# Kernel optimization log

Measured on AMD Instinct MI355X. Metric: run time of the kernel, lower is better.

## Reference

```python
"""Hybrid decoder trunk: DEPTH layers of a Griffin-style gated parallel mixer block
(LongNet dilated sliding-window attention + HGRN2 gated linear recurrence), wrapped
in a Conformer-style macaron pair of half-step SwiGLU FFNs, with a per-layer
cross-attention sub-layer into a fixed memory, and a final RMSNorm.

Inputs:
  x          (BATCH, SEQ, D_MODEL) float32   residual stream
  mem        (BATCH, N_MEM, D_MODEL) float32 memory tokens
  positions  (BATCH, SEQ) int32              token positions for rotary
  weights    stacked over layers with a leading DEPTH axis
Output:
  (BATCH, SEQ, D_MODEL) float32
"""
import jax, jax.numpy as jnp
from jax import lax

D_MODEL = 1024
BATCH = 4
SEQ = 4096
DEPTH = 2

N_MEM = 256
ATT_GROUPS = ((128, 1), (512, 4), (2048, 16))
N_ATT_GROUPS = len(ATT_GROUPS)
ATT_HEADS = 4
ATT_HEAD_DIM = 128
ATT_WIDTH = ATT_HEADS * ATT_HEAD_DIM
Q_BLOCK = 128
HGRN_EXPAND = 128
HGRN_WIDTH = D_MODEL
HGRN_HEADS = HGRN_WIDTH // HGRN_EXPAND
HGRN_CHUNK = 64
D_FF = 2816
X_HEADS = 4
X_HEAD_DIM = D_MODEL // X_HEADS
ROPE_THETA = 10000.0
EPS = 1e-6
IN_SIZES = (N_ATT_GROUPS * ATT_WIDTH,) * 3 + (HGRN_WIDTH,) * 4 + (D_MODEL,) * 2
N_IN = sum(IN_SIZES)


def rms_norm(x, g):
    xf = x.astype(jnp.float32)
    y = xf * lax.rsqrt(jnp.mean(xf * xf, axis=-1, keepdims=True) + EPS)
    return (y * g.astype(jnp.float32)).astype(x.dtype)


def swiglu(h, w_gu, w_down):
    gate, up = jnp.split(h @ w_gu, 2, axis=-1)
    return (jax.nn.silu(gate) * up) @ w_down


def rope_tables(positions, dim, dtype):
    inv_freq = ROPE_THETA ** (-jnp.arange(0, dim, 2, dtype=jnp.float32) / dim)
    ang = positions.astype(jnp.float32)[..., None] * inv_freq
    cos = jnp.cos(ang)[:, :, None, None, :].astype(dtype)
    sin = jnp.sin(ang)[:, :, None, None, :].astype(dtype)
    return cos, sin


def apply_rope(x, cos, sin):
    x1, x2 = jnp.split(x, 2, axis=-1)
    return jnp.concatenate([x1 * cos - x2 * sin, x2 * cos + x1 * sin], axis=-1)


def dilated_attention(q, k, v):
    """Causal LongNet-style mixture of dilations.
    q,k,v: (B,T,G,H,dh). Group g query at t attends keys t - j*d_g, j=0..window_g/d_g
    (gathered by stride). Head slot h of all groups is merged by weighting each group's
    output with its softmax denominator (i.e. a joint softmax over the union of keys).
    Returns (B,T,H*dh)."""
    B, T, G, H, dh = q.shape
    n_blk = T // Q_BLOCK
    scale = dh ** -0.5
    k_groups = [k[:, :, gi] for gi in range(G)]
    v_groups = [v[:, :, gi] for gi in range(G)]

    def block(b):
        t0 = b * Q_BLOCK
        tq = t0 + jnp.arange(Q_BLOCK)
        q_blk = lax.dynamic_slice_in_dim(q, t0, Q_BLOCK, axis=1)
        outs, lses = [], []
        for gi, (window, dil) in enumerate(ATT_GROUPS):
            j = jnp.arange(window // dil + 1)
            idx = tq[:, None] - dil * j[None, :]
            valid = idx >= 0
            idx = jnp.maximum(idx, 0)
            k_sel = k_groups[gi][:, idx]
            v_sel = v_groups[gi][:, idx]
            s = jnp.einsum('bqhd,bqjhd->bqhj', q_blk[:, :, gi], k_sel,
                           preferred_element_type=jnp.float32) * scale
            s = jnp.where(valid[None, :, None, :], s, -jnp.inf)
            m = jnp.max(s, axis=-1, keepdims=True)
            p = jnp.exp(s - m)
            den = jnp.sum(p, axis=-1)
            o = jnp.einsum('bqhj,bqjhd->bqhd', p, v_sel.astype(jnp.float32)) / den[..., None]
            outs.append(o)
            lses.append(m[..., 0] + jnp.log(den))
        w = jax.nn.softmax(jnp.stack(lses, axis=-1), axis=-1)
        o = jnp.einsum('bqhgd,bqhg->bqhd', jnp.stack(outs, axis=-2), w)
        return o.astype(q.dtype)

    o = lax.map(block, jnp.arange(n_blk))
    return o.transpose(1, 0, 2, 3, 4).reshape(B, T, H * dh)


def hgrn2_recurrence(q, f_logit, i, lb):
    """HGRN2 chunkwise: f = lb + (1-lb)*sigmoid(f_logit), S_t = diag(f_t) S_{t-1} + (1-f_t) i_t^T,
    o_t = S_t^T q_t. q,f_logit,i: (B,T,H,N); lb: (H*N,). Returns (B,T,H,N) float32."""
    B, T, H, N = q.shape
    C = HGRN_CHUNK
    NC = T // C
    lb = lb.reshape(H, N).astype(jnp.float32)
    f = lb + (1.0 - lb) * jax.nn.sigmoid(f_logit.astype(jnp.float32))
    g = jnp.log(f)
    k = 1.0 - f
    qs = q.astype(jnp.float32) * (N ** -0.5)

    def to_chunks(a):
        return a.reshape(B, NC, C, H, a.shape[-1]).transpose(1, 0, 3, 2, 4)

    causal = jnp.tril(jnp.ones((C, C), dtype=bool))

    def step(S, inp):
        qc, kc, vc, gc = inp
        b = jnp.cumsum(gc, axis=2)
        diff = b[:, :, :, None, :] - b[:, :, None, :, :]
        decay = jnp.exp(jnp.where(causal[:, :, None], diff, -jnp.inf))
        A = jnp.einsum('bhtn,bhsn,bhtsn->bhts', qc, kc, decay)
        o = (jnp.einsum('bhts,bhsv->bhtv', A, vc)
             + jnp.einsum('bhtn,bhnv->bhtv', qc * jnp.exp(b), S))
        b_last = b[:, :, -1:, :]
        S = (jnp.exp(b_last[:, :, 0, :])[..., None] * S
             + jnp.einsum('bhsn,bhsv->bhnv', kc * jnp.exp(b_last - b), vc))
        return S, o

    S0 = jnp.zeros((B, H, N, i.shape[-1]), jnp.float32)
    _, o = lax.scan(step, S0, (to_chunks(qs), to_chunks(k),
                               to_chunks(i.astype(jnp.float32)), to_chunks(g)))
    return o.transpose(1, 0, 3, 2, 4).reshape(B, T, H, -1)


def cross_attention(h, mem_n, wq, wkv, wo):
    B, T, _ = h.shape
    M = mem_n.shape[1]
    q = (h @ wq).reshape(B, T, X_HEADS, X_HEAD_DIM)
    k, v = jnp.split(mem_n @ wkv, 2, axis=-1)
    k = k.reshape(B, M, X_HEADS, X_HEAD_DIM)
    v = v.reshape(B, M, X_HEADS, X_HEAD_DIM)
    s = jnp.einsum('bthd,bmhd->bhtm', q, k, preferred_element_type=jnp.float32) * (X_HEAD_DIM ** -0.5)
    p = jax.nn.softmax(s, axis=-1)
    o = jnp.einsum('bhtm,bmhd->bthd', p, v.astype(jnp.float32)).astype(h.dtype)
    return o.reshape(B, T, X_HEADS * X_HEAD_DIM) @ wo


def setup_inputs(seed: int = 0) -> dict:
    key = jax.random.key(seed)
    ks = iter(jax.random.split(key, 32))
    f32 = jnp.float32

    def w(shape, fan_in):
        return jax.random.normal(next(ks), shape, f32) * (fan_in ** -0.5)

    def gain(shape):
        return 1.0 + 0.02 * jax.random.normal(next(ks), shape, f32)

    L = DEPTH
    return {
        "x": jax.random.normal(next(ks), (BATCH, SEQ, D_MODEL), f32),
        "mem": jax.random.normal(next(ks), (BATCH, N_MEM, D_MODEL), f32),
        "positions": jnp.broadcast_to(jnp.arange(SEQ, dtype=jnp.int32), (BATCH, SEQ)),
        "ffn1_norm": gain((L, D_MODEL)),
        "ffn1_w_gu": w((L, D_MODEL, 2 * D_FF), D_MODEL),
        "ffn1_w_down": w((L, D_FF, D_MODEL), D_FF),
        "mix_norm": gain((L, D_MODEL)),
        "w_in": w((L, D_MODEL, N_IN), D_MODEL),
        "hgrn_lower_bounds": 0.1 * jax.random.normal(next(ks), (L, HGRN_WIDTH), f32),
        "hgrn_head_norm": gain((L, HGRN_WIDTH)),
        "w_att_branch": w((L, ATT_WIDTH, D_MODEL), ATT_WIDTH),
        "w_hgrn_branch": w((L, HGRN_WIDTH, D_MODEL), HGRN_WIDTH),
        "w_mix_out": w((L, D_MODEL, D_MODEL), D_MODEL),
        "xattn_norm": gain((L, D_MODEL)),
        "mem_norm": gain((L, D_MODEL)),
        "xattn_wq": w((L, D_MODEL, X_HEADS * X_HEAD_DIM), D_MODEL),
        "xattn_wkv": w((L, D_MODEL, 2 * X_HEADS * X_HEAD_DIM), D_MODEL),
        "xattn_wo": w((L, X_HEADS * X_HEAD_DIM, D_MODEL), X_HEADS * X_HEAD_DIM),
        "ffn2_norm": gain((L, D_MODEL)),
        "ffn2_w_gu": w((L, D_MODEL, 2 * D_FF), D_MODEL),
        "ffn2_w_down": w((L, D_FF, D_MODEL), D_FF),
        "final_norm": gain((D_MODEL,)),
    }


def reference(x, mem, positions, ffn1_norm, ffn1_w_gu, ffn1_w_down, mix_norm, w_in,
              hgrn_lower_bounds, hgrn_head_norm, w_att_branch, w_hgrn_branch, w_mix_out,
              xattn_norm, mem_norm, xattn_wq, xattn_wkv, xattn_wo,
              ffn2_norm, ffn2_w_gu, ffn2_w_down, final_norm):
    B, T, _ = x.shape
    cos, sin = rope_tables(positions, ATT_HEAD_DIM, x.dtype)
    lb_p = jax.nn.softmax(hgrn_lower_bounds.astype(jnp.float32), axis=0)
    lb_all = jnp.cumsum(lb_p, axis=0) - lb_p[0]
    split_at = [sum(IN_SIZES[:n]) for n in range(1, len(IN_SIZES))]

    for l in range(DEPTH):
        x = x + 0.5 * swiglu(rms_norm(x, ffn1_norm[l]), ffn1_w_gu[l], ffn1_w_down[l])

        h = rms_norm(x, mix_norm[l])
        z = h @ w_in[l]
        q_a, k_a, v_a, q_b, f_b, i_b, og_b, gate_a, gate_b = jnp.split(z, split_at, axis=-1)
        att_shape = (B, T, N_ATT_GROUPS, ATT_HEADS, ATT_HEAD_DIM)
        q_a = apply_rope(q_a.reshape(att_shape), cos, sin)
        k_a = apply_rope(k_a.reshape(att_shape), cos, sin)
        v_a = v_a.reshape(att_shape)
        y_a = dilated_attention(q_a, k_a, v_a) @ w_att_branch[l]

        hg_shape = (B, T, HGRN_HEADS, HGRN_EXPAND)
        o_b = hgrn2_recurrence(q_b.reshape(hg_shape), f_b.reshape(hg_shape),
                               i_b.reshape(hg_shape), lb_all[l])
        o_b = rms_norm(o_b, hgrn_head_norm[l].reshape(HGRN_HEADS, HGRN_EXPAND))
        o_b = o_b.reshape(B, T, HGRN_WIDTH).astype(x.dtype) * jax.nn.silu(og_b)
        y_b = o_b @ w_hgrn_branch[l]

        merged = jax.nn.sigmoid(gate_a) * y_a + jax.nn.sigmoid(gate_b) * y_b
        x = x + merged @ w_mix_out[l]

        x = x + cross_attention(rms_norm(x, xattn_norm[l]), rms_norm(mem, mem_norm[l]),
                                xattn_wq[l], xattn_wkv[l], xattn_wo[l])

        x = x + 0.5 * swiglu(rms_norm(x, ffn2_norm[l]), ffn2_w_gu[l], ffn2_w_down[l])

    return rms_norm(x, final_norm)
```

## Files before the change

kernel.hip:

```cpp
#include <hip/hip_runtime.h>
#include <hip/hip_cooperative_groups.h>
#include <cstdio>
#include <cstdint>
namespace cg = cooperative_groups;
namespace pg8 {
#define PG8_LAS __attribute__((address_space(3)))
typedef unsigned short bf16_t;
typedef short bf16x8 __attribute__((ext_vector_type(8)));
typedef float f32x4 __attribute__((ext_vector_type(4)));
typedef unsigned u32x4 __attribute__((ext_vector_type(4)));
constexpr int BM = 256, BK = 64, HALF = 128, HTB = HALF * BK * 2  , STAGE_BYTES = 8 * HTB, NXCD = 8, WGM = 8;

__host__ __device__ __forceinline__ int lds_byte(int r, int c) { const int st = (r >> 4) * 2 + (c >> 5), rr = r & 15, cc = c & 31, ob = rr * 64 + cc * 2; return st * 1024 + (ob ^ (((ob >> 9) & 1) << 5)); }
__host__ __device__ __forceinline__ void stage_rc(int b, int& R, int& C) { const int st = b / 1024, sb = b % 1024, swz = sb ^ (((sb >> 9) & 1) << 5); R = (st >> 1) * 16 + swz / 64; C = (st & 1) * 32 + (swz % 64) / 2; }
__host__ __device__ __forceinline__ int perm32(int rho) { const int n = rho >> 4, i = rho & 15; return 8 * (i >> 2) + 4 * n + (i & 3); }

struct Unit { int pm, pn; };
struct Gemm { const bf16_t* A; const bf16_t* Bt; int M, N, K, lda, ldb; };

struct StaticOrder {
    int nM, nN, nwg, G, c;
    __host__ __device__ void init(int M, int N, int G_, int c_) { nM = M / BM; nN = N / BM; nwg = nM * nN; G = G_; c = c_; }
    __host__ __device__ bool next(int i, Unit& u) const {
        const long L = (long)i * G + c; if (L >= nwg) return false;
// ... 96 lines not shown
        }
        if constexpr (ALIGN_EPI) { if (wr == 0) PG8_BAR; }
        if constexpr (!Epi::AFTER_DRAIN) { E(acc, cur, wr, wc, fr, fq); S.done(cur); }
        if (!has_next) break;
#pragma unroll
        for (int a = 0; a < 2; ++a)
#pragma unroll
            for (int b = 0; b < 2; ++b)
#pragma unroll
                for (int m = 0; m < 4; ++m)
#pragma unroll
                    for (int n = 0; n < 2; ++n) acc[a][b][m][n] = (f32x4){0.f, 0.f, 0.f, 0.f};
        cur = nxt; cA = nA; cB = nB; ++ui;
        if constexpr (ALIGN_EPI) { if (wr == 1) PG8_BAR; }
    }
    PG8_WAIT_V(0);
    if constexpr (!ALIGN_EPI) { if (wr == 0) PG8_BAR; }
    PG8_BAR;
    if constexpr (Epi::AFTER_DRAIN) { E.fused(acc, cur, wr, wc, fr, fq, lds, wid, lane); S.done(cur); }
#undef PG8_SA
#undef PG8_SB
#undef PG8_STAGE
#undef PG8_LDA
#undef PG8_LDB
#undef PG8_MMA
#undef PG8_WAIT_V
#undef PG8_WAIT_L
#undef PG8_BAR
#undef PG8_SCHED
}
}

#define DI __device__ __forceinline__
#define LAS __attribute__((address_space(3)))
typedef unsigned short bf16;
typedef short bf16x8 __attribute__((ext_vector_type(8)));
typedef short s16x4 __attribute__((ext_vector_type(4)));
typedef float f32x4 __attribute__((ext_vector_type(4)));
typedef unsigned u32x4 __attribute__((ext_vector_type(4)));
typedef unsigned u32x2 __attribute__((ext_vector_type(2)));
using pg8::Unit;

constexpr int NB = 4, T = 4096, D = 1024, M = NB * T, DFF = 2816, NMEM = 256, MROWS = NB * NMEM;
constexpr int NATT = 4608, NH2 = 4096;
constexpr float EPS = 1e-6f;
constexpr int LDS_BYTES = 147456;

constexpr size_t MiB = 1u << 20;
constexpr size_t W_GU1 = 0, W_DN1 = W_GU1 + (size_t)2 * DFF * D * 2, W_IN = W_DN1 + (size_t)D * DFF * 2, W_AB = W_IN + (size_t)10752 * D * 2,
                 W_HB = W_AB + (size_t)D * 512 * 2, W_MO = W_HB + (size_t)D * D * 2, W_Q = W_MO + (size_t)D * D * 2, W_KV = W_Q + (size_t)D * D * 2,
                 W_O = W_KV + (size_t)2 * D * D * 2, W_GU2 = W_O + (size_t)D * D * 2, W_DN2 = W_GU2 + (size_t)2 * DFF * D * 2, W_END = W_DN2 + (size_t)D * DFF * 2;
static_assert(W_END <= 68 * MiB, "weights");
constexpr size_t WS_XB = 68 * MiB, WS_Z = 100 * MiB, WS_OG = 244 * MiB, WS_AO = 292 * MiB, WS_COS = 308 * MiB, WS_SIN = 312 * MiB, WS_MEMN = 316 * MiB,
                 WS_MEMK = 320 * MiB, WS_MEMVT = 322 * MiB, WS_SSQ = 324 * MiB, WS_DEC = 325 * MiB, WS_LSE = 326 * MiB, WS_CTL = 327 * MiB, CTL_BYTES = 65536, WS_END = 327 * MiB + CTL_BYTES;

DI float bf2f(unsigned short h) { return __uint_as_float((unsigned)h << 16); }
typedef __bf16 bf2_t __attribute__((ext_vector_type(2)));
typedef float f32x2_t __attribute__((ext_vector_type(2)));
DI unsigned pk2(float lo, float hi) { const bf2_t r = __builtin_convertvector((f32x2_t){lo, hi}, bf2_t); return __builtin_bit_cast(unsigned, r); }
DI unsigned f2bf(float f) { return pk2(f, 0.f) & 0xffffu; }
template <int N> DI float rr_add(float v) { return v + __int_as_float(__builtin_amdgcn_update_dpp(0, __float_as_int(v), 0x120 + N, 0xf, 0xf, false)); }
DI float row16_sum(float v) { v = rr_add<1>(v); v = rr_add<2>(v); v = rr_add<4>(v); v = rr_add<8>(v); return v; }
#define LBAR() do { asm volatile("s_waitcnt lgkmcnt(0)" ::: "memory"); __builtin_amdgcn_s_barrier(); asm volatile("" ::: "memory"); } while (0)
DI float lo16(unsigned u) { return __uint_as_float(u << 16); }
DI float hi16(unsigned u) { return __uint_as_float(u & 0xffff0000u); }
DI float wave_sum(float v) {
#pragma unroll
    for (int o = 1; o < 64; o <<= 1) v += __shfl_xor(v, o);
    return v;
}
DI float sigmoidf_(float x) { return 1.0f / (1.0f + __expf(-x)); }
DI bf16x8 mk8(u32x4 v) { return __builtin_bit_cast(bf16x8, v); }
#define MFMA16(a, b, c) __builtin_amdgcn_mfma_f32_16x16x32_bf16((a), (b), (c), 0, 0, 0)

DI float row_rstd(const float* ssq, int row) {
    const f32x4* p = (const f32x4*)(ssq + (size_t)row * 16);
    const f32x4 a = p[0], b = p[1], c = p[2], d = p[3];
    const float s = ((a[0] + a[1]) + (a[2] + a[3])) + ((b[0] + b[1]) + (b[2] + b[3])) + ((c[0] + c[1]) + (c[2] + c[3])) + ((d[0] + d[1]) + (d[2] + d[3]));
    return 1.0f / sqrtf(s * (1.0f / D) + EPS);
}
struct EpiZ {
    static constexpr bool PERM = true, AFTER_DRAIN = false;
    bf16* O; int ldc; const float* ssq;
    DI void operator()(const f32x4 (&acc)[2][2][4][2], const Unit& u, int wr, int wc, int fr, int fq) const {
        const int row0 = u.pm * 256 + wr * 64 + fr, col0 = u.pn * 256 + wc * 32 + 8 * fq;
#pragma unroll
        for (int ai = 0; ai < 2; ++ai)
#pragma unroll
            for (int m = 0; m < 4; ++m) {
                const int row = row0 + ai * 128 + m * 16;
                const float rs = ssq ? row_rstd(ssq, row) : 1.0f;
                bf16* rowp = O + (size_t)row * ldc + col0;
#pragma unroll
                for (int bj = 0; bj < 2; ++bj) {
                    const f32x4 v0 = acc[ai][bj][m][0] * rs, v1 = acc[ai][bj][m][1] * rs;
                    u32x4 w; w.x = pk2(v0[0], v0[1]); w.y = pk2(v0[2], v0[3]); w.z = pk2(v1[0], v1[1]); w.w = pk2(v1[2], v1[3]);
                    *(u32x4*)(rowp + bj * 128) = w;
                }
            }
    }
};
struct EpiSwiglu {
    static constexpr bool PERM = true, AFTER_DRAIN = false;
    bf16* H; const float* ssq;
    DI void operator()(const f32x4 (&acc)[2][2][4][2], const Unit& u, int wr, int wc, int fr, int fq) const {
        const int row0 = u.pm * 256 + wr * 64 + fr, col0 = u.pn * 128 + wc * 32 + 8 * fq;
#pragma unroll
// ... 22 lines not shown
#pragma unroll
            for (int m = 0; m < 4; ++m) {
                const int row = row0 + ai * 128 + m * 16; float ss = 0.f;
#pragma unroll
                for (int bj = 0; bj < 2; ++bj)
#pragma unroll
                    for (int n = 0; n < 2; ++n) {
                        const size_t off = (size_t)row * D + col0 + bj * 128 + n * 16;
                        const f32x4 x = *(const f32x4*)(xin + off) + acc[ai][bj][m][n] * alpha;
                        *(f32x4*)(xout + off) = x;
                        u32x2 w; w.x = pk2(x[0], x[1]); w.y = pk2(x[2], x[3]); *(u32x2*)(Xb + off) = w;
                        ss += (x[0] * x[0] + x[1] * x[1]) + (x[2] * x[2] + x[3] * x[3]);
                    }
                ss += __shfl_xor(ss, 16); ss += __shfl_xor(ss, 32);
                if (fq == 0) ssq[(size_t)row * 16 + u.pn * 4 + wc] = ss;
            }
    }
};
template <bool ADD> struct EpiGate {
    static constexpr bool PERM = true, AFTER_DRAIN = false;
    const bf16* Gt; int ldg; bf16* Mg; int ldm;
    DI void operator()(const f32x4 (&acc)[2][2][4][2], const Unit& u, int wr, int wc, int fr, int fq) const {
        const int row0 = u.pm * 256 + wr * 64 + fr, col0 = u.pn * 256 + wc * 32 + 8 * fq;
#pragma unroll
        for (int ai = 0; ai < 2; ++ai)
#pragma unroll
            for (int m = 0; m < 4; ++m) {
                const int row = row0 + ai * 128 + m * 16;
#pragma unroll
                for (int bj = 0; bj < 2; ++bj) {
                    const u32x4 gv = *(const u32x4*)(Gt + (size_t)row * ldg + col0 + bj * 128);
                    bf16* mp = Mg + (size_t)row * ldm + col0 + bj * 128;
                    u32x4 pv = (u32x4){0u, 0u, 0u, 0u}; if (ADD) pv = *(const u32x4*)mp;
                    float r[8];
#pragma unroll
                    for (int q = 0; q < 4; ++q) {
                        const float a0 = acc[ai][bj][m][q >> 1][(q & 1) * 2], a1 = acc[ai][bj][m][q >> 1][(q & 1) * 2 + 1];
                        r[2 * q] = sigmoidf_(lo16(gv[q])) * a0 + (ADD ? lo16(pv[q]) : 0.f);
                        r[2 * q + 1] = sigmoidf_(hi16(gv[q])) * a1 + (ADD ? hi16(pv[q]) : 0.f);
                    }
                    u32x4 w; w.x = pk2(r[0], r[1]); w.y = pk2(r[2], r[3]); w.z = pk2(r[4], r[5]); w.w = pk2(r[6], r[7]);
                    *(u32x4*)mp = w;
                }
            }
    }
};

template <class Epi>
DI void run_gemm(LAS unsigned char* lds, const bf16* A, int lda, const bf16* Bt, int ldb, int Mr, int N, int K, int G, int c, const Epi& E) {
    pg8::Gemm g{A, Bt, Mr, N, K, lda, ldb}; pg8::StaticOrder S; S.init(Mr, N, G, c);
    pg8::gemm_phase<Epi, pg8::StaticOrder, true, true>(lds, g, S, E);
}

DI void conv_item(const float* W, int K, int Nsrc, int Nout, bool GU, const float* gain, bf16* WT, LAS float* scr, int item, int lane) {
    const int nblk = Nout / 32, kb = item / nblk, nb = item % nblk, k0 = 64 * kb, n0 = 32 * nb;
    const int src0 = GU ? (((n0 & 255) >> 7) * DFF + 128 * (n0 >> 8) + (n0 & 127)) : n0;
#pragma unroll 8
    for (int i = 0; i < 32; ++i) { const int kk = 2 * i + (lane >> 5); const float g = gain ? gain[k0 + kk] : 1.0f;
        scr[kk * 33 + (lane & 31)] = W[(size_t)(k0 + kk) * Nsrc + src0 + (lane & 31)] * g; }
    asm volatile("s_waitcnt lgkmcnt(0)" ::: "memory");
    const int c = lane & 7;
#pragma unroll
    for (int j = 0; j < 4; ++j) { const int n = (lane >> 3) + 8 * j; const LAS float* s = scr + (8 * c) * 33 + n;
        u32x4 o; o.x = pk2(s[0 * 33], s[1 * 33]); o.y = pk2(s[2 * 33], s[3 * 33]); o.z = pk2(s[4 * 33], s[5 * 33]); o.w = pk2(s[6 * 33], s[7 * 33]);
        *(u32x4*)(WT + (size_t)(n0 + n) * K + k0 + 8 * c) = o; }
    asm volatile("s_waitcnt lgkmcnt(0)" ::: "memory");
}

struct Args { const void* in[22]; float* out; unsigned char* ws; };

DI void conv_weights(const Args& a, int l, LAS unsigned char* L, int gw, int NGW, int wave, int lane) {
    LAS float* scr = (LAS float*)(L + wave * 16384);
    unsigned char* ws = a.ws;
    int it = gw;
#define CONV(idx, K_, Ns_, No_, GU_, gidx, dst_) { const float* Wp = (const float*)a.in[idx] + (size_t)l * (K_) * (Ns_); const float* gp = (gidx) >= 0 ? (const float*)a.in[(gidx) >= 0 ? (gidx) : 0] + (size_t)l * (K_) : nullptr; \
        const int nitems = ((K_) / 64) * ((No_) / 32); for (; it < nitems; it += NGW) conv_item(Wp, K_, Ns_, No_, GU_, gp, (bf16*)(ws + (dst_)), scr, it, lane); it -= nitems; }
    CONV(4, D, 2 * DFF, 2 * DFF, true, 3, W_GU1)
    CONV(5, DFF, D, D, false, -1, W_DN1)
    CONV(7, D, 10752, 10752, false, 6, W_IN)
    CONV(10, 512, D, D, false, -1, W_AB)
    CONV(11, D, D, D, false, -1, W_HB)
    CONV(12, D, D, D, false, -1, W_MO)
    CONV(15, D, D, D, false, 13, W_Q)
    CONV(16, D, 2 * D, 2 * D, false, -1, W_KV)
    CONV(17, D, D, D, false, -1, W_O)
    CONV(19, D, 2 * DFF, 2 * DFF, true, 18, W_GU2)
    CONV(20, DFF, D, D, false, -1, W_DN2)
#undef CONV
}

DI void prologue_misc(const Args& a, int gw, int NGW, int lane, int gtid, int NGT) {
    unsigned char* ws = a.ws;
    const float* x = (const float*)a.in[0];
    bf16* Xb = (bf16*)(ws + WS_XB); float* ssq = (float*)(ws + WS_SSQ);
    for (int m = gw; m < M; m += NGW) {
        const f32x4* xr = (const f32x4*)(x + (size_t)m * D) + lane; float s = 0.f;
        unsigned long long* o8 = (unsigned long long*)(Xb + (size_t)m * D) + lane;
#pragma unroll
        for (int j = 0; j < 4; ++j) { const f32x4 v = xr[64 * j]; s += (v[0] * v[0] + v[1] * v[1]) + (v[2] * v[2] + v[3] * v[3]);
            o8[64 * j] = (unsigned long long)pk2(v[0], v[1]) | ((unsigned long long)pk2(v[2], v[3]) << 32); }
        s = wave_sum(s);
        if (lane < 16) ssq[(size_t)m * 16 + lane] = lane == 0 ? s : 0.f;
    }
    const float* mem = (const float*)a.in[1]; const float* mnorm = (const float*)a.in[14]; bf16* memN = (bf16*)(ws + WS_MEMN);
    for (int r = gw; r < 2 * MROWS; r += NGW) {
        const int l = r / MROWS, m = r % MROWS;
        const f32x4* xr = (const f32x4*)(mem + (size_t)m * D) + lane; const f32x4* gr = (const f32x4*)(mnorm + (size_t)l * D) + lane;
        f32x4 v[4]; float s = 0.f;
#pragma unroll
        for (int j = 0; j < 4; ++j) { v[j] = xr[64 * j]; s += (v[j][0] * v[j][0] + v[j][1] * v[j][1]) + (v[j][2] * v[j][2] + v[j][3] * v[j][3]); }
        const float rs = 1.0f / sqrtf(wave_sum(s) * (1.0f / D) + EPS);
        unsigned long long* o8 = (unsigned long long*)(memN + (size_t)r * D) + lane;
#pragma unroll
        for (int j = 0; j < 4; ++j) { const f32x4 g = gr[64 * j]; const f32x4 y = v[j] * rs * g;
            o8[64 * j] = (unsigned long long)pk2(y[0], y[1]) | ((unsigned long long)pk2(y[2], y[3]) << 32); }
    }
    const int* pos = (const int*)a.in[2]; float* cosT = (float*)(ws + WS_COS); float* sinT = (float*)(ws + WS_SIN);
    for (int idx = gtid; idx < M * 64; idx += NGT) {
        const int row = idx >> 6, i = idx & 63;
        const float inv = exp2f(-(float)(2 * i) * (1.0f / 128.0f) * 13.287712379549449f);
        const float ang = (float)pos[row] * inv;
        double rv = (double)ang * 0.15915494309189535; rv -= floor(rv);
        const float fr = (float)rv;
        cosT[idx] = __builtin_amdgcn_cosf(fr); sinT[idx] = __builtin_amdgcn_sinf(fr);
    }
}

DI void rope8(u32x4 x1, u32x4 x2, const float* cp, const float* sp, u32x4& o1, u32x4& o2) {
    const f32x4 c0 = *(const f32x4*)cp, c1 = *(const f32x4*)(cp + 4), s0 = *(const f32x4*)sp, s1 = *(const f32x4*)(sp + 4);
#pragma unroll
    for (int q = 0; q < 4; ++q) {
        const float ca = q < 2 ? c0[2 * q] : c1[2 * q - 4], cb = q < 2 ? c0[2 * q + 1] : c1[2 * q - 3];
        const float sa = q < 2 ? s0[2 * q] : s1[2 * q - 4], sb = q < 2 ? s0[2 * q + 1] : s1[2 * q - 3];
        const float a0 = lo16(x1[q]), a1 = hi16(x1[q]), b0 = lo16(x2[q]), b1 = hi16(x2[q]);
        o1[q] = pk2(a0 * ca - b0 * sa, a1 * cb - b1 * sb);
        o2[q] = pk2(b0 * ca + a0 * sa, b1 * cb + a1 * sb);
    }
}
constexpr int KSTR = 272, VSTR = 528, KL_BYTES = 256 * KSTR;
DI unsigned vt_off(int dh, int kgrp) { return (unsigned)(dh * VSTR + ((kgrp ^ ((dh >> 3) & 7)) << 3)); }
// ... 174 lines not shown
            kg[r] = (1.0f - lbv) * (1.0f - sg); run += __logf(f); cs[r] = run; }
        asm volatile("s_waitcnt vmcnt(0)" ::: "memory");
        TOT[rg * 128 + n] = run;
        __syncthreads();
        const float t0 = TOT[n], t1 = TOT[128 + n], t2 = TOT[256 + n], t3 = TOT[384 + n];
        const float off = rg == 0 ? 0.f : (rg == 1 ? t0 : (rg == 2 ? t0 + t1 : t0 + t1 + t2));
        const float bmid = t0 + t1, blast = (t0 + t1) + (t2 + t3);
        const float qscale = 0.08838834764831845f;
        float kh[16];
#pragma unroll
        for (int r = 0; r < 16; ++r) { const float bt = off + cs[r]; const float qs = q[r] * qscale; const int row = 16 * rg + r;
            if (!DRY) base[(size_t)r * NH2] = (bf16)f2bf(qs * __expf(bt));
            *(LAS unsigned short*)(L + H1_QA + row * 272 + n * 2) = (unsigned short)f2bf(qs * __expf(bt - bmid));
            *(LAS unsigned short*)(L + H1_KA + row * 272 + n * 2) = (unsigned short)f2bf(kg[r] * __expf(bmid - bt));
            kh[r] = kg[r] * __expf(blast - bt); }
        u32x4 k0, k1, v0, v1;
#pragma unroll
        for (int qd = 0; qd < 4; ++qd) { k0[qd] = pk2(kh[2 * qd], kh[2 * qd + 1]); k1[qd] = pk2(kh[8 + 2 * qd], kh[9 + 2 * qd]);
            v0[qd] = (unsigned)vr[2 * qd] | ((unsigned)vr[2 * qd + 1] << 16); v1[qd] = (unsigned)vr[8 + 2 * qd] | ((unsigned)vr[9 + 2 * qd] << 16); }
        bf16* slot = Z2 + (size_t)(tok0 + (n >> 1)) * NH2 + h * 128 + (n & 1) * 64 + 16 * rg;
        if (!DRY) { *(u32x4*)(slot + 1024) = k0; *(u32x4*)(slot + 1024 + 8) = k1;
        *(u32x4*)(slot + 2048) = v0; *(u32x4*)(slot + 2048 + 8) = v1; }
        *(LAS u32x4*)(L + H1_VT + n * 144 + 32 * rg) = v0; *(LAS u32x4*)(L + H1_VT + n * 144 + 32 * rg + 16) = v1;
        if (!DRY && rg == 0) DEC[(size_t)unit * 128 + n] = __expf(blast);
        __syncthreads();
        bf16x8 bq[4];
#pragma unroll
        for (int k4 = 0; k4 < 4; ++k4) bq[k4] = *(const LAS bf16x8*)(L + H1_QA + (16 * tt + fr) * 272 + (32 * k4 + 8 * fq) * 2);
        f32x4 at[4];
#pragma unroll
        for (int st = 0; st < 4; ++st) { at[st] = (f32x4){0.f, 0.f, 0.f, 0.f};
            if (st <= tt) {
#pragma unroll
                for (int k4 = 0; k4 < 4; ++k4) { const bf16x8 av = *(const LAS bf16x8*)(L + H1_KA + (16 * st + fr) * 272 + (32 * k4 + 8 * fq) * 2); at[st] = MFMA16(av, bq[k4], at[st]); }
                if (st == tt) {
#pragma unroll
                    for (int e = 0; e < 4; ++e) if (4 * fq + e > fr) at[st][e] = 0.f; }
            } }
        bf16x8 pf[2];
#pragma unroll
        for (int pp = 0; pp < 2; ++pp) { u32x4 pw; pw.x = pk2(at[2 * pp][0], at[2 * pp][1]); pw.y = pk2(at[2 * pp][2], at[2 * pp][3]); pw.z = pk2(at[2 * pp + 1][0], at[2 * pp + 1][1]); pw.w = pk2(at[2 * pp + 1][2], at[2 * pp + 1][3]); pf[pp] = mk8(pw); }
#pragma unroll
        for (int vi = 0; vi < 4; ++vi) { const int vt = 4 * vh + vi; f32x4 o = (f32x4){0.f, 0.f, 0.f, 0.f};
#pragma unroll
            for (int pp = 0; pp < 2; ++pp) { const LAS unsigned char* vp = L + H1_VT + (16 * vt + fr) * 144 + (32 * pp + 4 * fq) * 2;
                const s16x4 lo = *(const LAS s16x4*)vp, hi = *(const LAS s16x4*)(vp + 32);
                const bf16x8 vb = __builtin_shufflevector(lo, hi, 0, 1, 2, 3, 4, 5, 6, 7); o = MFMA16(vb, pf[pp], o); }
            if (!DRY) OI[((size_t)(unit * 4 + tt) * 8 + vt) * 64 + lane] = (unsigned long long)pk2(o[0], o[1]) | ((unsigned long long)pk2(o[2], o[3]) << 32);
            }
    }
}

constexpr int H2_BUF = 36352, H2_KHT = 17408, H2_DEC = 35840;
template <bool DRY> DI void hgrn2_phase(LAS unsigned char* L, bf16* Z2, const float* DEC, const unsigned long long* OI, int bh, int tid) {
    const int w = __builtin_amdgcn_readfirstlane(tid >> 6), lane = tid & 63, fr = lane & 15, fq = lane >> 4;
    const int b = bh >> 3, h = bh & 7, unit0 = bh * 64, vcol = 16 * w + fr;
    u32x4 sq[2], sk[2]; f32x4 sd = (f32x4){0.f, 0.f, 0.f, 0.f};
#define H2_LOAD(cc) do { const int tok0_ = b * T + 64 * (cc); _Pragma("unroll") for (int i = 0; i < 2; ++i) { const int p = tid + 512 * i, row = p >> 4, cb = p & 15; \
        const bf16* rp = Z2 + (size_t)(tok0_ + row) * NH2 + h * 128 + 8 * cb; sq[i] = *(const u32x4*)rp; sk[i] = *(const u32x4*)(rp + 1024); } \
        if (tid < 32) sd = *(const f32x4*)(DEC + (size_t)(unit0 + (cc)) * 128 + 4 * tid); } while (0)
#define H2_WRITE(bi) do { LAS unsigned char* B_ = L + (bi) * H2_BUF; _Pragma("unroll") for (int i = 0; i < 2; ++i) { const int p = tid + 512 * i, row = p >> 4, cb = p & 15; \
        *(LAS u32x4*)(B_ + row * 272 + 16 * cb) = sq[i]; *(LAS u32x4*)(B_ + H2_KHT + (2 * row + (cb >> 3)) * 144 + 16 * (cb & 7)) = sk[i]; } \
        if (tid < 32) *(LAS f32x4*)(B_ + H2_DEC + 16 * tid) = sd; } while (0)
#define H2_PRIV(cc, VT_, OI_) do { const int tok0_ = b * T + 64 * (cc); \
        const bf16* vp_ = Z2 + (size_t)(tok0_ + (vcol >> 1)) * NH2 + 2048 + h * 128 + (vcol & 1) * 64 + 8 * fq; VT_[0] = *(const u32x4*)vp_; VT_[1] = *(const u32x4*)(vp_ + 32); \
        _Pragma("unroll") for (int tt_ = 0; tt_ < 4; ++tt_) OI_[tt_] = OI[((size_t)((unit0 + (cc)) * 4 + tt_) * 8 + w) * 64 + lane]; } while (0)
    u32x4 vtf[2]; unsigned long long oi[4];
    H2_LOAD(0); H2_WRITE(0); H2_PRIV(0, vtf, oi);
    f32x4 S[8];
#pragma unroll
    for (int nt = 0; nt < 8; ++nt) S[nt] = (f32x4){0.f, 0.f, 0.f, 0.f};
    __syncthreads();
    for (int c = 0; c < 64; ++c) {
        LAS unsigned char* Bc = L + (c & 1) * H2_BUF;
        asm volatile("" : "+v"(vtf[0]), "+v"(vtf[1]), "+v"(oi[0]), "+v"(oi[1]), "+v"(oi[2]), "+v"(oi[3]));
        u32x4 nvt[2]; unsigned long long noi[4];
        const int cn = c + 1 < 64 ? c + 1 : c;
        H2_LOAD(cn); H2_PRIV(cn, nvt, noi);
        bf16x8 qa[4][4];
#pragma unroll
        for (int tt = 0; tt < 4; ++tt)
#pragma unroll
            for (int np = 0; np < 4; ++np) { const LAS unsigned char* qp = Bc + (16 * tt + fr) * 272 + (32 * np + 4 * fq) * 2;
                const s16x4 lo = *(const LAS s16x4*)qp, hi = *(const LAS s16x4*)(qp + 32); qa[tt][np] = __builtin_shufflevector(lo, hi, 0, 1, 2, 3, 4, 5, 6, 7); }
        bf16x8 sb[4];
#pragma unroll
        for (int np = 0; np < 4; ++np) { u32x4 pw; pw.x = pk2(S[2 * np][0], S[2 * np][1]); pw.y = pk2(S[2 * np][2], S[2 * np][3]); pw.z = pk2(S[2 * np + 1][0], S[2 * np + 1][1]); pw.w = pk2(S[2 * np + 1][2], S[2 * np + 1][3]); sb[np] = mk8(pw); }
        f32x4 o[4];
#pragma unroll
        for (int tt = 0; tt < 4; ++tt) { const unsigned lo = (unsigned)oi[tt], hi = (unsigned)(oi[tt] >> 32); o[tt] = (f32x4){lo16(lo), hi16(lo), lo16(hi), hi16(hi)}; }
#pragma unroll
        for (int np = 0; np < 4; ++np)
#pragma unroll
            for (int tt = 0; tt < 4; ++tt) o[tt] = MFMA16(sb[np], qa[tt][np], o[tt]);
        const int tok0 = b * T + 64 * c;
        if (!DRY) {
#pragma unroll
            for (int tt = 0; tt < 4; ++tt) *(unsigned long long*)(Z2 + (size_t)(tok0 + 16 * tt + fr) * NH2 + h * 128 + 16 * w + 4 * fq) = (unsigned long long)pk2(o[tt][0], o[tt][1]) | ((unsigned long long)pk2(o[tt][2], o[tt][3]) << 32);
        } else { asm volatile("" :: "v"(o[0]), "v"(o[1]), "v"(o[2]), "v"(o[3])); }
        bf16x8 ka[8][2];
#pragma unroll
        for (int nt = 0; nt < 8; ++nt)
#pragma unroll
            for (int ks = 0; ks < 2; ++ks) ka[nt][ks] = *(const LAS bf16x8*)(Bc + H2_KHT + (16 * nt + fr) * 144 + (32 * ks + 8 * fq) * 2);
#pragma unroll
        for (int nt = 0; nt < 8; ++nt) { const f32x4 dv = *(const LAS f32x4*)(Bc + H2_DEC + (16 * nt + 4 * fq) * 4); S[nt] = S[nt] * dv; }
#pragma unroll
        for (int ks = 0; ks < 2; ++ks)
#pragma unroll
            for (int nt = 0; nt < 8; ++nt) S[nt] = MFMA16(ka[nt][ks], mk8(vtf[ks]), S[nt]);
        if (c + 1 < 64) H2_WRITE((c + 1) & 1);
        vtf[0] = nvt[0]; vtf[1] = nvt[1];
#pragma unroll
        for (int i = 0; i < 4; ++i) oi[i] = noi[i];
        LBAR();
    }
#undef H2_LOAD
#undef H2_WRITE
#undef H2_PRIV
}
DI void hgrn3_phase(bf16* Z2, const float* gain, int gtid, int NGT) {
    for (int idx = gtid; idx < M * 8 * 16; idx += NGT) {
        const int j = idx & 15, item = idx >> 4, h = item & 7, tok = item >> 3;
        const bf16* op = Z2 + (size_t)tok * NH2 + h * 128 + 8 * j; bf16* gp = Z2 + (size_t)tok * NH2 + 3072 + h * 128 + 8 * j;
        const u32x4 ov = *(const u32x4*)op, gv = *(const u32x4*)gp;
        const f32x4 g0 = *(const f32x4*)(gain + h * 128 + 8 * j), g1 = *(const f32x4*)(gain + h * 128 + 8 * j + 4);
        float of[8], gf[8]; float ss = 0.f;
#pragma unroll
        for (int q = 0; q < 4; ++q) { of[2 * q] = lo16(ov[q]); of[2 * q + 1] = hi16(ov[q]); gf[2 * q] = lo16(gv[q]); gf[2 * q + 1] = hi16(gv[q]); ss += of[2 * q] * of[2 * q] + of[2 * q + 1] * of[2 * q + 1]; }
        ss = row16_sum(ss);
        const float rstd = __builtin_amdgcn_rsqf(ss * (1.0f / 128.0f) + EPS);
        float r[8];
#pragma unroll
        for (int q = 0; q < 8; ++q) { const float gn = q < 4 ? g0[q & 3] : g1[q & 3]; r[q] = of[q] * rstd * gn * (gf[q] * __builtin_amdgcn_rcpf(1.0f + __expf(-gf[q]))); }
        u32x4 w; w.x = pk2(r[0], r[1]); w.y = pk2(r[2], r[3]); w.z = pk2(r[4], r[5]); w.w = pk2(r[6], r[7]);
        *(u32x4*)gp = w;
    }
}

#define XB_TMO      128
#define XB_XCNT(j)  (256  + 64 * (j))
#define XB_XSUB(j)  (1280 + 64 * (j))
#define XB_XGEN(j)  (2304 + 64 * (j))
#define XB_TOP      3328
#define XB_TOPGEN   3392
#define XCD_BAR_WORDS 3456
#define XB_SPIN_CAP (1u << 18)

__device__ __forceinline__ unsigned xb_ld(unsigned* p)              { return __hip_atomic_load(p, __ATOMIC_RELAXED, __HIP_MEMORY_SCOPE_AGENT); }
__device__ __forceinline__ unsigned xb_add(unsigned* p, unsigned v) { return __hip_atomic_fetch_add(p, v, __ATOMIC_RELAXED, __HIP_MEMORY_SCOPE_AGENT); }
__device__ __forceinline__ unsigned xb_xcc_id() { return (unsigned)__builtin_amdgcn_s_getreg((3 << 11) | 20) & 0xFu; }
#define XB_SPIN(cond, bar) do { unsigned _sp = 0; while (cond) { __builtin_amdgcn_s_sleep(1); \
    if ((++_sp & 255u) == 0u) { if (xb_ld(&(bar)[XB_TMO])) break; if (_sp > XB_SPIN_CAP) { atomicAdd(&(bar)[XB_TMO], 1u); break; } } } } while (0)

struct XcdBarrier {
    unsigned* bar; unsigned x;
    volatile LAS unsigned* st;
};

__device__ __forceinline__ XcdBarrier xcd_barrier_post(unsigned* bar, volatile LAS unsigned* st) {
    XcdBarrier b; b.bar = bar; b.x = xb_xcc_id(); b.st = st;
    if (threadIdx.x == 0) (void)xb_add(&bar[XB_XCNT(b.x)], 1u);
    return b;
// ... 22 lines not shown
        if (nloc == 0u) { xcd_barrier_complete(bar, b.x, nloc, nx); b.st[0] = nloc; b.st[1] = nx; }
        const unsigned old = xb_add(&bar[XB_XSUB(b.x)], 1u);
        const unsigned gen = old / nloc;
        if (old + 1u == (gen + 1u) * nloc) {
            __builtin_amdgcn_fence(__ATOMIC_RELEASE, "agent");
            asm volatile("s_waitcnt vmcnt(0)" ::: "memory");
            const unsigned og = xb_add(&bar[XB_TOP], 1u);
            const unsigned tg = og / nx;
            if (og + 1u == (tg + 1u) * nx) xb_add(&bar[XB_TOPGEN], 1u);
            else XB_SPIN(xb_ld(&bar[XB_TOPGEN]) == tg, bar);
            __builtin_amdgcn_fence(__ATOMIC_ACQUIRE, "agent");
            xb_add(&bar[XB_XGEN(b.x)], 1u);
            asm volatile("s_waitcnt vmcnt(0)" ::: "memory");
        } else {
            XB_SPIN(xb_ld(&bar[XB_XGEN(b.x)]) == gen, bar);
            __builtin_amdgcn_fence(__ATOMIC_ACQUIRE, "agent");
            asm volatile("s_waitcnt vmcnt(0)" ::: "memory");
        }
    }
    __syncthreads();
}

#ifndef PROBE_SYNC
#define PROBE_SYNC 0
#endif
#ifndef PROBE_ATT
#define PROBE_ATT 0
#endif
#ifndef PROBE_GEMM
#define PROBE_GEMM 0
#endif
#ifndef PROBE_HG
#define PROBE_HG 0
#endif
#ifndef PROBE_CONV
#define PROBE_CONV 0
#endif
#define GSYNC() do { xcd_barrier(xbar); if (PROBE_SYNC) xcd_barrier(xbar); } while (0)
#define REP(n) for (int rep_ = 0; rep_ < 1 + (n); ++rep_)
#define FRESH() size_t zoff_ = 0; asm volatile("" : "+s"(zoff_)); unsigned char* ws = a.ws + zoff_; int tid = threadIdx.x; asm volatile("" : "+v"(tid)); \
    const int lane = tid & 63, wave = __builtin_amdgcn_readfirstlane(tid >> 6); int G = gridDim.x, bid = blockIdx.x; asm volatile("" : "+s"(G), "+s"(bid)); \
    const int gw = bid * 8 + wave, NGW = G * 8, gtid = bid * 512 + tid, NGT = G * 512; float* X = (float*)((unsigned char*)a.out + zoff_); \
    bf16* Xb = (bf16*)(ws + WS_XB); float* ssq = (float*)(ws + WS_SSQ); bf16* Z = (bf16*)(ws + WS_Z); \
    (void)lane; (void)gw; (void)NGW; (void)gtid; (void)NGT; (void)Xb; (void)ssq; (void)Z; (void)X;

__global__ void __launch_bounds__(512, 2) fwd_megakernel(Args a) {
    extern __shared__ __attribute__((aligned(16))) unsigned char lds_raw[];
    LAS unsigned char* L = (LAS unsigned char*)lds_raw;
    volatile LAS unsigned* MISC = (volatile LAS unsigned*)(L + LDS_BYTES - 64);
    if (threadIdx.x < 16) MISC[threadIdx.x] = 0u;
    __syncthreads();
    const XcdBarrier xbar = xcd_barrier_post((unsigned*)(a.ws + WS_CTL), MISC);

    REP(PROBE_CONV) { FRESH(); conv_weights(a, 0, L, gw, NGW, wave, lane); }
    { FRESH(); prologue_misc(a, gw, NGW, lane, gtid, NGT); }
    cg::this_grid().sync();

    for (int l = 0; l < 2; ++l) {
        if (l > 0) { REP(PROBE_CONV) { FRESH(); conv_weights(a, l, L, gw, NGW, wave, lane); } GSYNC(); }
        REP(PROBE_GEMM) { FRESH(); run_gemm(L, Xb, D, (const bf16*)(ws + W_GU1), D, M, 2 * DFF, D, G, bid, EpiSwiglu{Z, ssq}); }
        GSYNC();
        { FRESH(); run_gemm(L, Z, DFF, (const bf16*)(ws + W_DN1), DFF, M, D, DFF, G, bid, EpiResid{l == 0 ? (const float*)a.in[0] : X, X, Xb, ssq, 0.5f}); }
        GSYNC();
        REP(PROBE_GEMM) { FRESH(); run_gemm(L, Xb, D, (const bf16*)(ws + W_IN), D, M, NATT, D, G, bid, EpiZ{Z, NATT, ssq}); }
        GSYNC();
        REP(PROBE_ATT) { FRESH(); dil_attn_phase(L, Z, (const float*)(ws + WS_COS), (const float*)(ws + WS_SIN), (bf16*)(ws + WS_OG), (float*)(ws + WS_LSE), G, bid, tid); }
        GSYNC();
        REP(PROBE_GEMM) { FRESH(); run_gemm(L, Xb, D, (const bf16*)(ws + W_IN) + (size_t)NATT * D, D, M, NH2, D, G, bid, EpiZ{Z, NH2, ssq}); }
        { FRESH(); merge_phase((const bf16*)(ws + WS_OG), (const float*)(ws + WS_LSE), (bf16*)(ws + WS_AO), gtid, NGT); }
        GSYNC();
#if PROBE_HG & 1
        { FRESH(); hgrn1_phase<true>(L, Z, (const float*)a.in[8], l, (float*)(ws + WS_DEC), (unsigned long long*)(ws + WS_OG), G, bid, tid); }
#endif
        { FRESH(); hgrn1_phase<false>(L, Z, (const float*)a.in[8], l, (float*)(ws + WS_DEC), (unsigned long long*)(ws + WS_OG), G, bid, tid); }
        GSYNC();
        { FRESH();
#if PROBE_HG & 2
          if (bid < 32) { hgrn2_phase<true>(L, Z, (const float*)(ws + WS_DEC), (const unsigned long long*)(ws + WS_OG), bid, tid); __syncthreads(); }
#endif
          if (bid < 32) hgrn2_phase<false>(L, Z, (const float*)(ws + WS_DEC), (const unsigned long long*)(ws + WS_OG), bid, tid);
          else {
            const bf16* memN = (const bf16*)(ws + WS_MEMN) + (size_t)l * MROWS * D; const bf16* Wkv = (const bf16*)(ws + W_KV);
            run_gemm(L, memN, D, Wkv, D, MROWS, D, D, G - 32, bid - 32, EpiZ{(bf16*)(ws + WS_MEMK), D, nullptr});
            run_gemm(L, Wkv + (size_t)D * D, D, memN, D, D, MROWS, D, G - 32, G - 1 - bid, EpiZ{(bf16*)(ws + WS_MEMVT), MROWS, nullptr});
          } }
        GSYNC();
        { FRESH(); hgrn3_phase(Z, (const float*)a.in[9] + (size_t)l * D, gtid, NGT); }
        GSYNC();
        REP(PROBE_GEMM) { FRESH(); run_gemm(L, Xb, D, (const bf16*)(ws + W_IN) + (size_t)(NATT + NH2) * D, D, M, 2048, D, G, bid, EpiZ{Z, NH2, ssq}); }
        GSYNC();
        { FRESH(); run_gemm(L, (const bf16*)(ws + WS_AO), 512, (const bf16*)(ws + W_AB), 512, M, D, 512, G, bid, EpiGate<false>{Z, NH2, Z + 2048, NH2}); }
        { FRESH(); run_gemm(L, Z + 3072, NH2, (const bf16*)(ws + W_HB), D, M, D, D, G, bid, EpiGate<true>{Z + 1024, NH2, Z + 2048, NH2}); }
        GSYNC();
        { FRESH(); run_gemm(L, Z + 2048, NH2, (const bf16*)(ws + W_MO), D, M, D, D, G, bid, EpiResid{X, X, Xb, ssq, 1.0f}); }
        GSYNC();
        REP(PROBE_GEMM) { FRESH(); run_gemm(L, Xb, D, (const bf16*)(ws + W_Q), D, M, D, D, G, bid, EpiZ{Z, D, ssq}); }
        GSYNC();
        REP(PROBE_ATT) { FRESH(); xattn_phase(L, Z, (const bf16*)(ws + WS_MEMK), (const bf16*)(ws + WS_MEMVT), Z + (size_t)M * D, G, bid, tid); }
        GSYNC();
        { FRESH(); run_gemm(L, Z + (size_t)M * D, D, (const bf16*)(ws + W_O), D, M, D, D, G, bid, EpiResid{X, X, Xb, ssq, 1.0f}); }
        GSYNC();
        REP(PROBE_GEMM) { FRESH(); run_gemm(L, Xb, D, (const bf16*)(ws + W_GU2), D, M, 2 * DFF, D, G, bid, EpiSwiglu{Z, ssq}); }
        GSYNC();
        { FRESH(); run_gemm(L, Z, DFF, (const bf16*)(ws + W_DN2), DFF, M, D, DFF, G, bid, EpiResid{X, X, Xb, ssq, 0.5f}); }
        GSYNC();
    }
    { FRESH();
      const float* fg = (const float*)a.in[21];
      for (int m = gw; m < M; m += NGW) {
        f32x4* xr = (f32x4*)(X + (size_t)m * D) + lane; const f32x4* gr = (const f32x4*)fg + lane;
        f32x4 v[4]; float s = 0.f;
#pragma unroll
        for (int j = 0; j < 4; ++j) { v[j] = xr[64 * j]; s += (v[j][0] * v[j][0] + v[j][1] * v[j][1]) + (v[j][2] * v[j][2] + v[j][3] * v[j][3]); }
        const float rs = 1.0f / sqrtf(wave_sum(s) * (1.0f / D) + EPS);
#pragma unroll
        for (int j = 0; j < 4; ++j) xr[64 * j] = v[j] * rs * gr[64 * j];
      } }
}

extern "C" void kernel_launch(void* const* d_in, const int* in_sizes, int n_in, void* d_out, int out_size, void* d_ws, size_t ws_size, hipStream_t stream) {
    static int grid = 0;
    if (grid == 0) {
        if (n_in != 22 || out_size != M * D || ws_size < WS_END) { fprintf(stderr, "kernel_launch: unexpected shapes (n_in %d out %d ws %zu)\n", n_in, out_size, ws_size); grid = -1; return; }
        int dev = 0, cus = 0, per_cu = 0;
        hipGetDevice(&dev); hipDeviceGetAttribute(&cus, hipDeviceAttributeMultiprocessorCount, dev);
        hipFuncSetAttribute((const void*)fwd_megakernel, hipFuncAttributeMaxDynamicSharedMemorySize, LDS_BYTES);
        hipOccupancyMaxActiveBlocksPerMultiprocessor(&per_cu, (const void*)fwd_megakernel, 512, LDS_BYTES);
        if (per_cu < 1) { fprintf(stderr, "kernel_launch: occupancy query reports %d blocks per CU\n", per_cu); grid = -1; return; }
        grid = cus;
        if (grid < 64) { fprintf(stderr, "kernel_launch: too few CUs (%d)\n", grid); grid = -1; return; }
    }
    if (grid < 0) return;
    if (hipMemsetAsync((char*)d_ws + WS_CTL, 0, CTL_BYTES, stream) != hipSuccess) { fprintf(stderr, "kernel_launch: memset failed\n"); return; }
    Args a{};
    for (int i = 0; i < 22; ++i) a.in[i] = d_in[i];
    a.out = (float*)d_out; a.ws = (unsigned char*)d_ws;
    void* args[] = {&a};
    hipError_t e = hipLaunchCooperativeKernel((const void*)fwd_megakernel, dim3(grid), dim3(512), args, LDS_BYTES, stream);
    if (e != hipSuccess) fprintf(stderr, "cooperative launch failed: %s (grid %d)\n", hipGetErrorString(e), grid);
}
```

Before: 3.648 ms.

## Overlap layer-1 weight conversion and memory KV projection with HGRN2 recurrence phase

Removes the separate layer-1 weight-conversion phase and its grid sync. Layer-1 weights are now converted by the blocks left idle during the HGRN2 recurrence, split across the two layers so that no buffer is overwritten before its last layer-0 use. The HGRN2 recurrence is spread over 64 blocks instead of 32, with each block handling half the value columns. The memory K/V projections for both layers are computed up front in layer 0 into separate buffers. The change needs more workspace and at least 128 CUs, and it depends on careful ordering of weight-buffer reuse.

```diff
diff --git a/kernel.hip b/kernel.hip
--- a/kernel.hip
+++ b/kernel.hip
@@ -172,7 +172,7 @@
                  W_O = W_KV + (size_t)2 * D * D * 2, W_GU2 = W_O + (size_t)D * D * 2, W_DN2 = W_GU2 + (size_t)2 * DFF * D * 2, W_END = W_DN2 + (size_t)D * DFF * 2;
 static_assert(W_END <= 68 * MiB, "weights");
 constexpr size_t WS_XB = 68 * MiB, WS_Z = 100 * MiB, WS_OG = 244 * MiB, WS_AO = 292 * MiB, WS_COS = 308 * MiB, WS_SIN = 312 * MiB, WS_MEMN = 316 * MiB,
-                 WS_MEMK = 320 * MiB, WS_MEMVT = 322 * MiB, WS_SSQ = 324 * MiB, WS_DEC = 325 * MiB, WS_LSE = 326 * MiB, WS_CTL = 327 * MiB, CTL_BYTES = 65536, WS_END = 327 * MiB + CTL_BYTES;
+                 WS_MEMK = 320 * MiB, WS_MEMVT = 322 * MiB, WS_SSQ = 324 * MiB, WS_DEC = 325 * MiB, WS_LSE = 326 * MiB, WS_CTL = 327 * MiB, CTL_BYTES = 65536, WS_WKV1 = 328 * MiB, WS_MEMK1 = 332 * MiB, WS_MEMVT1 = 334 * MiB, WS_END = 336 * MiB;
 
 DI float bf2f(unsigned short h) { return __uint_as_float((unsigned)h << 16); }
 typedef __bf16 bf2_t __attribute__((ext_vector_type(2)));
@@ -301,9 +301,9 @@
     pg8::gemm_phase<Epi, pg8::StaticOrder, true, true>(lds, g, S, E);
 }
 
-DI void conv_item(const float* W, int K, int Nsrc, int Nout, bool GU, const float* gain, bf16* WT, LAS float* scr, int item, int lane) {
+DI void conv_item(const float* W, int K, int Nsrc, int srcoff, int Nout, bool GU, const float* gain, bf16* WT, LAS float* scr, int item, int lane) {
     const int nblk = Nout / 32, kb = item / nblk, nb = item % nblk, k0 = 64 * kb, n0 = 32 * nb;
-    const int src0 = GU ? (((n0 & 255) >> 7) * DFF + 128 * (n0 >> 8) + (n0 & 127)) : n0;
+    const int src0 = srcoff + (GU ? (((n0 & 255) >> 7) * DFF + 128 * (n0 >> 8) + (n0 & 127)) : n0);
 #pragma unroll 8
     for (int i = 0; i < 32; ++i) { const int kk = 2 * i + (lane >> 5); const float g = gain ? gain[k0 + kk] : 1.0f;
         scr[kk * 33 + (lane & 31)] = W[(size_t)(k0 + kk) * Nsrc + src0 + (lane & 31)] * g; }
@@ -318,23 +318,39 @@
 
 struct Args { const void* in[22]; float* out; unsigned char* ws; };
 
-DI void conv_weights(const Args& a, int l, LAS unsigned char* L, int gw, int NGW, int wave, int lane) {
+template <int SET> DI void conv_weights(const Args& a, LAS unsigned char* L, int gw, int NGW, int wave, int lane) {
     LAS float* scr = (LAS float*)(L + wave * 16384);
     unsigned char* ws = a.ws;
     int it = gw;
-#define CONV(idx, K_, Ns_, No_, GU_, gidx, dst_) { const float* Wp = (const float*)a.in[idx] + (size_t)l * (K_) * (Ns_); const float* gp = (gidx) >= 0 ? (const float*)a.in[(gidx) >= 0 ? (gidx) : 0] + (size_t)l * (K_) : nullptr; \
-        const int nitems = ((K_) / 64) * ((No_) / 32); for (; it < nitems; it += NGW) conv_item(Wp, K_, Ns_, No_, GU_, gp, (bf16*)(ws + (dst_)), scr, it, lane); it -= nitems; }
-    CONV(4, D, 2 * DFF, 2 * DFF, true, 3, W_GU1)
-    CONV(5, DFF, D, D, false, -1, W_DN1)
-    CONV(7, D, 10752, 10752, false, 6, W_IN)
-    CONV(10, 512, D, D, false, -1, W_AB)
-    CONV(11, D, D, D, false, -1, W_HB)
-    CONV(12, D, D, D, false, -1, W_MO)
-    CONV(15, D, D, D, false, 13, W_Q)
-    CONV(16, D, 2 * D, 2 * D, false, -1, W_KV)
-    CONV(17, D, D, D, false, -1, W_O)
-    CONV(19, D, 2 * DFF, 2 * DFF, true, 18, W_GU2)
-    CONV(20, DFF, D, D, false, -1, W_DN2)
+#define CONV(l_, idx, K_, Ns_, so_, No_, GU_, gidx, dst_) { const float* Wp = (const float*)a.in[idx] + (size_t)(l_) * (K_) * (Ns_); const float* gp = (gidx) >= 0 ? (const float*)a.in[(gidx) >= 0 ? (gidx) : 0] + (size_t)(l_) * (K_) : nullptr; \
+        const int nitems = ((K_) / 64) * ((No_) / 32); for (; it < nitems; it += NGW) conv_item(Wp, K_, Ns_, so_, No_, GU_, gp, (bf16*)(ws + (dst_)), scr, it, lane); it -= nitems; }
+    if (SET == 0) {
+        CONV(0, 4, D, 2 * DFF, 0, 2 * DFF, true, 3, W_GU1)
+        CONV(0, 5, DFF, D, 0, D, false, -1, W_DN1)
+        CONV(0, 7, D, 10752, 0, 10752, false, 6, W_IN)
+        CONV(0, 10, 512, D, 0, D, false, -1, W_AB)
+        CONV(0, 11, D, D, 0, D, false, -1, W_HB)
+        CONV(0, 12, D, D, 0, D, false, -1, W_MO)
+        CONV(0, 15, D, D, 0, D, false, 13, W_Q)
+        CONV(0, 16, D, 2 * D, 0, 2 * D, false, -1, W_KV)
+        CONV(1, 16, D, 2 * D, 0, 2 * D, false, -1, WS_WKV1)
+        CONV(0, 17, D, D, 0, D, false, -1, W_O)
+        CONV(0, 19, D, 2 * DFF, 0, 2 * DFF, true, 18, W_GU2)
+        CONV(0, 20, DFF, D, 0, D, false, -1, W_DN2)
+    } else if (SET == 1) {
+        CONV(1, 4, D, 2 * DFF, 0, 2 * DFF, true, 3, W_GU1)
+        CONV(1, 5, DFF, D, 0, D, false, -1, W_DN1)
+        CONV(1, 7, D, 10752, 0, 8704, false, 6, W_IN)
+    } else {
+        CONV(1, 7, D, 10752, 8704, 2048, false, 6, W_IN + (size_t)8704 * D * 2)
+        CONV(1, 10, 512, D, 0, D, false, -1, W_AB)
+        CONV(1, 11, D, D, 0, D, false, -1, W_HB)
+        CONV(1, 12, D, D, 0, D, false, -1, W_MO)
+        CONV(1, 15, D, D, 0, D, false, 13, W_Q)
+        CONV(1, 17, D, D, 0, D, false, -1, W_O)
+        CONV(1, 19, D, 2 * DFF, 0, 2 * DFF, true, 18, W_GU2)
+        CONV(1, 20, DFF, D, 0, D, false, -1, W_DN2)
+    }
 #undef CONV
 }
 
@@ -615,8 +631,9 @@
 }
 
 constexpr int H2_BUF = 36352, H2_KHT = 17408, H2_DEC = 35840;
-template <bool DRY> DI void hgrn2_phase(LAS unsigned char* L, bf16* Z2, const float* DEC, const unsigned long long* OI, int bh, int tid) {
-    const int w = __builtin_amdgcn_readfirstlane(tid >> 6), lane = tid & 63, fr = lane & 15, fq = lane >> 4;
+template <bool DRY> DI void hgrn2_phase(LAS unsigned char* L, bf16* Z2, const float* DEC, const unsigned long long* OI, int bh2, int tid) {
+    const int wv = __builtin_amdgcn_readfirstlane(tid >> 6), lane = tid & 63, fr = lane & 15, fq = lane >> 4;
+    const int bh = bh2 >> 1, w = 4 * (bh2 & 1) + (wv & 3); const bool cw = wv < 4;
     const int b = bh >> 3, h = bh & 7, unit0 = bh * 64, vcol = 16 * w + fr;
     u32x4 sq[2], sk[2]; f32x4 sd = (f32x4){0.f, 0.f, 0.f, 0.f};
 #define H2_LOAD(cc) do { const int tok0_ = b * T + 64 * (cc); _Pragma("unroll") for (int i = 0; i < 2; ++i) { const int p = tid + 512 * i, row = p >> 4, cb = p & 15; \
@@ -640,6 +657,7 @@
         u32x4 nvt[2]; unsigned long long noi[4];
         const int cn = c + 1 < 64 ? c + 1 : c;
         H2_LOAD(cn); H2_PRIV(cn, nvt, noi);
+        if (cw) {
         bf16x8 qa[4][4];
 #pragma unroll
         for (int tt = 0; tt < 4; ++tt)
@@ -672,6 +690,7 @@
         for (int ks = 0; ks < 2; ++ks)
 #pragma unroll
             for (int nt = 0; nt < 8; ++nt) S[nt] = MFMA16(ka[nt][ks], mk8(vtf[ks]), S[nt]);
+        }
         if (c + 1 < 64) H2_WRITE((c + 1) & 1);
         vtf[0] = nvt[0]; vtf[1] = nvt[1];
 #pragma unroll
@@ -800,12 +819,11 @@
     __syncthreads();
     const XcdBarrier xbar = xcd_barrier_post((unsigned*)(a.ws + WS_CTL), MISC);
 
-    REP(PROBE_CONV) { FRESH(); conv_weights(a, 0, L, gw, NGW, wave, lane); }
+    REP(PROBE_CONV) { FRESH(); conv_weights<0>(a, L, gw, NGW, wave, lane); }
     { FRESH(); prologue_misc(a, gw, NGW, lane, gtid, NGT); }
     cg::this_grid().sync();
 
     for (int l = 0; l < 2; ++l) {
-        if (l > 0) { REP(PROBE_CONV) { FRESH(); conv_weights(a, l, L, gw, NGW, wave, lane); } GSYNC(); }
         REP(PROBE_GEMM) { FRESH(); run_gemm(L, Xb, D, (const bf16*)(ws + W_GU1), D, M, 2 * DFF, D, G, bid, EpiSwiglu{Z, ssq}); }
         GSYNC();
         { FRESH(); run_gemm(L, Z, DFF, (const bf16*)(ws + W_DN1), DFF, M, D, DFF, G, bid, EpiResid{l == 0 ? (const float*)a.in[0] : X, X, Xb, ssq, 0.5f}); }
@@ -824,14 +842,20 @@
         GSYNC();
         { FRESH();
 #if PROBE_HG & 2
-          if (bid < 32) { hgrn2_phase<true>(L, Z, (const float*)(ws + WS_DEC), (const unsigned long long*)(ws + WS_OG), bid, tid); __syncthreads(); }
+          if (bid < 64) { hgrn2_phase<true>(L, Z, (const float*)(ws + WS_DEC), (const unsigned long long*)(ws + WS_OG), bid, tid); __syncthreads(); }
 #endif
-          if (bid < 32) hgrn2_phase<false>(L, Z, (const float*)(ws + WS_DEC), (const unsigned long long*)(ws + WS_OG), bid, tid);
-          else {
-            const bf16* memN = (const bf16*)(ws + WS_MEMN) + (size_t)l * MROWS * D; const bf16* Wkv = (const bf16*)(ws + W_KV);
-            run_gemm(L, memN, D, Wkv, D, MROWS, D, D, G - 32, bid - 32, EpiZ{(bf16*)(ws + WS_MEMK), D, nullptr});
-            run_gemm(L, Wkv + (size_t)D * D, D, memN, D, D, MROWS, D, G - 32, G - 1 - bid, EpiZ{(bf16*)(ws + WS_MEMVT), MROWS, nullptr});
-          } }
+          if (bid < 64) hgrn2_phase<false>(L, Z, (const float*)(ws + WS_DEC), (const unsigned long long*)(ws + WS_OG), bid, tid);
+          else if (l == 0) {
+            const int G2 = G - 64, c2 = bid - 64;
+#pragma unroll
+            for (int ll = 0; ll < 2; ++ll) {
+                const bf16* memN = (const bf16*)(ws + WS_MEMN) + (size_t)ll * MROWS * D; const bf16* Wkv = (const bf16*)(ws + (ll ? WS_WKV1 : W_KV));
+                run_gemm(L, memN, D, Wkv, D, MROWS, D, D, G2, (c2 + 32 * ll) % G2, EpiZ{(bf16*)(ws + (ll ? WS_MEMK1 : WS_MEMK)), D, nullptr});
+                run_gemm(L, Wkv + (size_t)D * D, D, memN, D, D, MROWS, D, G2, (c2 + 32 * ll + 16) % G2, EpiZ{(bf16*)(ws + (ll ? WS_MEMVT1 : WS_MEMVT)), MROWS, nullptr});
+            }
+            conv_weights<1>(a, L, c2 * 8 + wave, G2 * 8, wave, lane);
+          } else conv_weights<2>(a, L, (bid - 64) * 8 + wave, (G - 64) * 8, wave, lane);
+        }
         GSYNC();
         { FRESH(); hgrn3_phase(Z, (const float*)a.in[9] + (size_t)l * D, gtid, NGT); }
         GSYNC();
@@ -844,7 +868,7 @@
         GSYNC();
         REP(PROBE_GEMM) { FRESH(); run_gemm(L, Xb, D, (const bf16*)(ws + W_Q), D, M, D, D, G, bid, EpiZ{Z, D, ssq}); }
         GSYNC();
-        REP(PROBE_ATT) { FRESH(); xattn_phase(L, Z, (const bf16*)(ws + WS_MEMK), (const bf16*)(ws + WS_MEMVT), Z + (size_t)M * D, G, bid, tid); }
+        REP(PROBE_ATT) { FRESH(); xattn_phase(L, Z, (const bf16*)(ws + (l ? WS_MEMK1 : WS_MEMK)), (const bf16*)(ws + (l ? WS_MEMVT1 : WS_MEMVT)), Z + (size_t)M * D, G, bid, tid); }
         GSYNC();
         { FRESH(); run_gemm(L, Z + (size_t)M * D, D, (const bf16*)(ws + W_O), D, M, D, D, G, bid, EpiResid{X, X, Xb, ssq, 1.0f}); }
         GSYNC();
@@ -876,7 +900,7 @@
         hipOccupancyMaxActiveBlocksPerMultiprocessor(&per_cu, (const void*)fwd_megakernel, 512, LDS_BYTES);
         if (per_cu < 1) { fprintf(stderr, "kernel_launch: occupancy query reports %d blocks per CU\n", per_cu); grid = -1; return; }
         grid = cus;
-        if (grid < 64) { fprintf(stderr, "kernel_launch: too few CUs (%d)\n", grid); grid = -1; return; }
+        if (grid < 128) { fprintf(stderr, "kernel_launch: too few CUs (%d)\n", grid); grid = -1; return; }
     }
     if (grid < 0) return;
     if (hipMemsetAsync((char*)d_ws + WS_CTL, 0, CTL_BYTES, stream) != hipSuccess) { fprintf(stderr, "kernel_launch: memset failed\n"); return; }
```

After: 3.501 ms. 4.0% less time.
